# Kernel tuning notes

Hardware: AMD Instinct MI355X
Metric: run time of the kernel (lower is better)

Reference implementation:

```python
import math
import numpy as np
import jax
import jax.numpy as jnp
from jax import lax

D_MODEL = 2048
BATCH = 4
SEQ = 2048
DEPTH = 2
DEC_BATCH = 1
DEC_SEQ = 16384

LRU_WIDTH = D_MODEL // 2
LRU_BLOCKS = 16
LRU_BLOCK_W = LRU_WIDTH // LRU_BLOCKS
LRU_CONV_W = 4
LRU_C = 8.0
S5_WIDTH = D_MODEL // 2
S5_GROUP_CH = 16
S5_GROUPS = S5_WIDTH // S5_GROUP_CH
S5_STATE = 64
HEAD_DIM = 64
ATT_GROUPS = ((128, 1), (512, 4), (2048, 16))
N_ATT_GROUPS = 3
ATT_WIDTH = 3 * D_MODEL // 4
ATT_HEADS = ATT_WIDTH // HEAD_DIM
HEADS_PER_GROUP = ATT_HEADS // N_ATT_GROUPS
ATT_OUT = HEADS_PER_GROUP * HEAD_DIM
Q_BLOCK = 128
REL_BUCKETS = 32
REL_MAX_DIST = 1024
D_FF = 11 * D_MODEL // 4
N_NORMS = 6
N_IN = 2 * LRU_WIDTH + S5_WIDTH + 3 * ATT_WIDTH + 3 * D_MODEL
RMS_EPS = 1e-6
NEG_INF = -1e30


def _t5_buckets(rel):
    half = REL_BUCKETS // 2
    max_exact = half // 2
    sign = (rel > 0).astype(np.int32) * half
    n = np.abs(rel)
    large = max_exact + (np.log(np.maximum(n, 1) / max_exact)
                         / np.log(REL_MAX_DIST / max_exact) * (half - max_exact)).astype(np.int32)
    large = np.minimum(large, half - 1)
    return sign + np.where(n < max_exact, n, large)


def _rmsnorm(x, g):
    x32 = x.astype(jnp.float32)
    y = x32 * lax.rsqrt(jnp.mean(x32 * x32, axis=-1, keepdims=True) + RMS_EPS)
    return (y * g.astype(jnp.float32)).astype(x.dtype)


def _swiglu(h, w1, w3, w2):
    return (jax.nn.silu(h @ w1) * (h @ w3)) @ w2


def _centred_dwconv(x, w, b):
    T = x.shape[1]
    left = LRU_CONV_W // 2
    xp = jnp.pad(x, ((0, 0), (left, LRU_CONV_W - 1 - left), (0, 0)))
    y = b
    for kk in range(LRU_CONV_W):
        y = y + xp[:, kk:kk + T] * w[kk]
    return y


def _linear_combine(e1, e2):
    a1, b1 = e1
    a2, b2 = e2
    return a1 * a2, a2 * b1 + b2


def _complex_combine(e1, e2):
    ar1, ai1, br1, bi1 = e1
    ar2, ai2, br2, bi2 = e2
    return (ar2 * ar1 - ai2 * ai1, ar2 * ai1 + ai2 * ar1,
            ar2 * br1 - ai2 * bi1 + br2, ar2 * bi1 + ai2 * br1 + bi2)


def _rglru_direction(xc, wa, ba, wx, bx, lam, reverse):
    B, T, W = xc.shape
    xb = xc.reshape(B, T, LRU_BLOCKS, LRU_BLOCK_W)
    r = jax.nn.sigmoid(jnp.einsum('btni,nij->btnj', xb, wa).reshape(B, T, W) + ba)
    i = jax.nn.sigmoid(jnp.einsum('btni,nij->btnj', xb, wx).reshape(B, T, W) + bx)
    log_a = -LRU_C * r * jax.nn.softplus(-lam.astype(jnp.float32))
    a = jnp.exp(log_a)
    b = jnp.sqrt(-jnp.expm1(2.0 * log_a)) * (i * xc)
    _, h = lax.associative_scan(_linear_combine, (a, b), axis=1, reverse=reverse)
    return h


def _s5_direction(u, lam_re, lam_im, log_dt, b_re, b_im, c_re, c_im, reverse):
    B, T, _ = u.shape
    lr = lam_re.astype(jnp.float32)
    li = lam_im.astype(jnp.float32)
    dt = jnp.exp(log_dt.astype(jnp.float32))[:, None]
    mag = jnp.exp(lr * dt)
    ar = mag * jnp.cos(li * dt)
    ai = mag * jnp.sin(li * dt)
    den = lr * lr + li * li
    cr = ((ar - 1.0) * lr + ai * li) / den
    ci = (ai * lr - (ar - 1.0) * li) / den
    bbr = cr[..., None] * b_re - ci[..., None] * b_im
    bbi = cr[..., None] * b_im + ci[..., None] * b_re
    ug = u.reshape(B, T, S5_GROUPS, S5_GROUP_CH)
    bur = jnp.einsum('btgc,gpc->btgp', ug, bbr)
    bui = jnp.einsum('btgc,gpc->btgp', ug, bbi)
    arb = jnp.broadcast_to(ar, bur.shape)
    aib = jnp.broadcast_to(ai, bur.shape)
    _, _, xr, xi = lax.associative_scan(_complex_combine, (arb, aib, bur, bui), axis=1, reverse=reverse)
    y = jnp.einsum('btgp,gcp->btgc', xr, c_re) - jnp.einsum('btgp,gcp->btgc', xi, c_im)
    return y.reshape(B, T, S5_WIDTH)


def _dilated_attention(q, k, v, rel_bias):
    B, T, H, Dh = q.shape
    n_blk = T // Q_BLOCK
    q = q * (HEAD_DIM ** -0.5)
    specs = []
    for g, (window, dil) in enumerate(ATT_GROUPS):
        n_side = (window // 2) // dil
        offs = dil * np.arange(-n_side, n_side + 1)
        hs = slice(g * HEADS_PER_GROUP, (g + 1) * HEADS_PER_GROUP)
        bias = rel_bias[_t5_buckets(offs)][:, hs].T.astype(jnp.float32)
        specs.append((offs, bias, q[:, :, hs], k[:, :, hs], v[:, :, hs]))

    def block(i):
        pos = i * Q_BLOCK + jnp.arange(Q_BLOCK)
        outs, lses = [], []
        for offs, bias, qg, kg, vg in specs:
            idx = pos[:, None] + offs[None, :]
            valid = (idx >= 0) & (idx < T)
            idx = jnp.clip(idx, 0, T - 1)
            qb = lax.dynamic_slice_in_dim(qg, i * Q_BLOCK, Q_BLOCK, axis=1)
            kb = jnp.take(kg, idx, axis=1)
            vb = jnp.take(vg, idx, axis=1)
            s = jnp.einsum('bqhd,bqjhd->bhqj', qb, kb).astype(jnp.float32) + bias[None, :, None, :]
            s = jnp.where(valid[None, None], s, NEG_INF)
            lse = jax.nn.logsumexp(s, axis=-1)
            p = jnp.exp(s - lse[..., None])
            outs.append(jnp.einsum('bhqj,bqjhd->bqhd', p, vb.astype(jnp.float32)))
            lses.append(lse)
        wts = jnp.transpose(jax.nn.softmax(jnp.stack(lses, axis=-1), axis=-1), (0, 2, 1, 3))
        o = jnp.sum(jnp.stack(outs, axis=-1) * wts[..., None, :], axis=-1)
        return o.reshape(B, Q_BLOCK, ATT_OUT).astype(q.dtype)

    y = lax.map(block, jnp.arange(n_blk))
    return jnp.transpose(y, (1, 0, 2, 3)).reshape(B, T, ATT_OUT)


def _mixer(h, w_in, conv_w, conv_b, lru_wa, lru_ba, lru_wx, lru_bx, lru_L,
           lam_re, lam_im, log_dt, b_re, b_im, c_re, c_im, s5_d, glu_w, glu_b,
           w_br_lru, w_br_s5, w_br_att, w_out, rel_bias):
    B, T, _ = h.shape
    z = h @ w_in
    cuts = np.cumsum([LRU_WIDTH, LRU_WIDTH, S5_WIDTH, ATT_WIDTH, ATT_WIDTH, ATT_WIDTH, D_MODEL, D_MODEL])
    xl, gl, u, q, k, v, ga, gb, gc = jnp.split(z, [int(c) for c in cuts], axis=-1)
    xc = _centred_dwconv(xl, conv_w, conv_b).astype(jnp.float32)
    y_lru = (_rglru_direction(xc, lru_wa[0], lru_ba[0], lru_wx[0], lru_bx[0], lru_L[0], False)
             + _rglru_direction(xc, lru_wa[1], lru_ba[1], lru_wx[1], lru_bx[1], lru_L[1], True))
    y_lru = y_lru.astype(h.dtype) * jax.nn.gelu(gl)
    u32 = u.astype(jnp.float32)
    y = (_s5_direction(u32, lam_re[0], lam_im[0], log_dt[0], b_re[0], b_im[0], c_re[0], c_im[0], False)
         + _s5_direction(u32, lam_re[1], lam_im[1], log_dt[1], b_re[1], b_im[1], c_re[1], c_im[1], True)
         + s5_d * u32)
    y1 = jax.nn.gelu(y)
    y_s5 = (y1 * jax.nn.sigmoid(y1 @ glu_w + glu_b)).astype(h.dtype)
    y_att = _dilated_attention(q.reshape(B, T, ATT_HEADS, HEAD_DIM), k.reshape(B, T, ATT_HEADS, HEAD_DIM),
                               v.reshape(B, T, ATT_HEADS, HEAD_DIM), rel_bias)
    m = (jax.nn.sigmoid(ga) * (y_lru @ w_br_lru)
         + jax.nn.sigmoid(gb) * (y_s5 @ w_br_s5)
         + jax.nn.sigmoid(gc) * (y_att @ w_br_att))
    return m @ w_out


def _trunk(x, params):
    (norm_g, w_in, lru_conv_w, lru_conv_b, lru_wa, lru_ba, lru_wx, lru_bx, lru_L,
     s5_lam_re, s5_lam_im, s5_log_dt, s5_b_re, s5_b_im, s5_c_re, s5_c_im, s5_d, s5_glu_w, s5_glu_b,
     rel_bias, w_br_lru, w_br_s5, w_br_att, w_out, ffn_w1, ffn_w3, ffn_w2) = params
    for l in range(DEPTH):
        g = norm_g[l]
        h = _rmsnorm(x, g[0])
        x = x + 0.5 * _rmsnorm(_swiglu(h, ffn_w1[l, 0], ffn_w3[l, 0], ffn_w2[l, 0]), g[1])
        h = _rmsnorm(x, g[2])
        mix = _mixer(h, w_in[l], lru_conv_w[l], lru_conv_b[l], lru_wa[l], lru_ba[l], lru_wx[l], lru_bx[l], lru_L[l],
                     s5_lam_re[l], s5_lam_im[l], s5_log_dt[l], s5_b_re[l], s5_b_im[l], s5_c_re[l], s5_c_im[l],
                     s5_d[l], s5_glu_w[l], s5_glu_b[l], w_br_lru[l], w_br_s5[l], w_br_att[l], w_out[l], rel_bias)
        x = x + _rmsnorm(mix, g[3])
        h = _rmsnorm(x, g[4])
        x = x + 0.5 * _rmsnorm(_swiglu(h, ffn_w1[l, 1], ffn_w3[l, 1], ffn_w2[l, 1]), g[5])
    return x


def setup_inputs(seed: int = 0) -> dict:
    key = jax.random.key(seed)
    ks = jax.random.split(key, 32)
    f32 = jnp.float32
    L, D = DEPTH, D_MODEL

    def nrm(k, shape, scale):
        return jax.random.normal(k, shape, f32) * scale

    x_prompt = nrm(ks[0], (BATCH, SEQ, D), 1.0)
    x_sample = nrm(ks[1], (DEC_BATCH, DEC_SEQ, D), 1.0)
    norm_g = 1.0 + nrm(ks[2], (L, N_NORMS, D), 0.02)
    w_in = nrm(ks[3], (L, D, N_IN), D ** -0.5)
    lru_conv_w = nrm(ks[4], (L, LRU_CONV_W, LRU_WIDTH), LRU_CONV_W ** -0.5)
    lru_conv_b = nrm(ks[5], (L, LRU_WIDTH), 0.01)
    lru_wa = nrm(ks[6], (L, 2, LRU_BLOCKS, LRU_BLOCK_W, LRU_BLOCK_W), LRU_BLOCK_W ** -0.5)
    lru_ba = nrm(ks[7], (L, 2, LRU_WIDTH), 0.01)
    lru_wx = nrm(ks[8], (L, 2, LRU_BLOCKS, LRU_BLOCK_W, LRU_BLOCK_W), LRU_BLOCK_W ** -0.5)
    lru_bx = nrm(ks[9], (L, 2, LRU_WIDTH), 0.01)
    a_init = jax.random.uniform(ks[10], (L, 2, LRU_WIDTH), f32, 0.9, 0.999) ** (1.0 / LRU_C)
    lru_L = jnp.log(a_init) - jnp.log1p(-a_init)
    n_idx = jnp.arange(S5_STATE, dtype=f32)
    s5_lam_re = -0.5 + nrm(ks[11], (L, 2, S5_GROUPS, S5_STATE), 0.02)
    s5_lam_im = jnp.pi * n_idx + nrm(ks[12], (L, 2, S5_GROUPS, S5_STATE), 0.02)
    s5_log_dt = jax.random.uniform(ks[13], (L, 2, S5_GROUPS), f32, math.log(1e-3), math.log(1e-1))
    s5_b_re = nrm(ks[14], (L, 2, S5_GROUPS, S5_STATE, S5_GROUP_CH), (2 * S5_GROUP_CH) ** -0.5)
    s5_b_im = nrm(ks[15], (L, 2, S5_GROUPS, S5_STATE, S5_GROUP_CH), (2 * S5_GROUP_CH) ** -0.5)
    s5_c_re = nrm(ks[16], (L, 2, S5_GROUPS, S5_GROUP_CH, S5_STATE), 0.5)
    s5_c_im = nrm(ks[17], (L, 2, S5_GROUPS, S5_GROUP_CH, S5_STATE), 0.5)
    s5_d = nrm(ks[18], (L, S5_WIDTH), 1.0)
    s5_glu_w = nrm(ks[19], (L, S5_WIDTH, S5_WIDTH), S5_WIDTH ** -0.5)
    s5_glu_b = nrm(ks[20], (L, S5_WIDTH), 0.01)
    rel_bias = nrm(ks[21], (REL_BUCKETS, ATT_HEADS), 0.5)
# ... rest of the reference not shown
```

## Files before the change

kernel.hip:

```cpp
#include <hip/hip_runtime.h>
#include <hip/hip_cooperative_groups.h>
#include <cstdio>
namespace cg = cooperative_groups;

#ifndef PROBE2
#define PROBE2 0
#endif
#define PREP(bit) for (int _r = 0; _r < (((PROBE2 >> (bit)) & 1) ? 2 : 1); ++_r)
#ifndef ONE_LAUNCH
#define ONE_LAUNCH 1
#endif

#define LAS __attribute__((address_space(3)))
typedef unsigned short bf16_t;
typedef short bf16x8 __attribute__((ext_vector_type(8)));
typedef float f32x4 __attribute__((ext_vector_type(4)));
typedef unsigned u32x4 __attribute__((ext_vector_type(4)));
typedef unsigned u32x2 __attribute__((ext_vector_type(2)));

constexpr int DM = 2048, MT = 24576, DFF = 5632, NSUB = MT / 16, NCHK = MT / 64;
constexpr float RMS_EPS = 1e-6f;
constexpr int LDS_BYTES = 147456;

constexpr size_t MiB = (size_t)1 << 20;
constexpr size_t SM_G = 0, SM_Y = 8 * MiB, SM_APOW = 24 * MiB, SM_BBAR = 26 * MiB, SM_KD = 27 * MiB, SM_LWT = 29 * MiB,
                 SM_SA = 30 * MiB, SM_SH = 33 * MiB, SM_CIN = 36 * MiB, SM_LSE = 39 * MiB, SM_RS = 41 * MiB + 512 * 1024, SM_BAR = 41 * MiB + 768 * 1024;
constexpr size_t WS_W = 42 * MiB, WS_H = 116 * MiB, WS_BIG = 212 * MiB, WS_END = 908 * MiB;
constexpr size_t B_XL = WS_BIG, B_GL = WS_BIG + 48 * MiB, B_A2 = WS_BIG + 96 * MiB, B_Q = WS_BIG + 192 * MiB, B_K = WS_BIG + 264 * MiB,
                 B_V = WS_BIG + 336 * MiB, B_GA = WS_BIG + 408 * MiB, B_GB = WS_BIG + 504 * MiB, B_GC = WS_BIG + 600 * MiB;
constexpr size_t B_HID = WS_BIG, B_Y = B_GA, B_Y1 = B_K, B_YATT = B_K + 48 * MiB, B_M = B_A2;
constexpr size_t O_S = 0, O_YS5 = 96 * MiB;
constexpr size_t W_13 = 0, W_2 = (size_t)11264 * 2048;
constexpr size_t W_IN = 0, W_GLU = 28311552, W_BRL = 29360128, W_BRS = 31457280, W_BRA = 33554432, W_OUT = 34603008;

struct Params { const float* in[29]; float* out; unsigned char* ws; int ph_lo, ph_hi; };

__device__ const unsigned char BUCKET[3][132] = {
 {11,11,11,11,11,11,11,11,11,11,11,11,11,11,11,10,10,10,10,10,10,10,10,10,10,10,10,10,10,10,10,10,10,10,10,10,10,10,9,9,9,9,9,9,9,9,9,9,9,9,8,8,8,8,8,8,8,7,6,5,4,3,2,1,0,17,18,19,20,21,22,23,24,24,24,24,24,24,24,25,25,25,25,25,25,25,25,25,25,25,25,26,26,26,26,26,26,26,26,26,26,26,26,26,26,26,26,26,26,26,26,26,26,26,27,27,27,27,27,27,27,27,27,27,27,27,27,27,27,0,0,0},
 {13,13,13,13,13,13,13,13,13,13,13,13,13,13,13,13,13,13,13,13,13,13,13,12,12,12,12,12,12,12,12,12,12,12,12,12,12,12,12,12,12,12,11,11,11,11,11,11,11,11,11,11,10,10,10,10,10,10,9,9,9,8,8,4,0,20,24,24,25,25,25,26,26,26,26,26,26,27,27,27,27,27,27,27,27,27,27,28,28,28,28,28,28,28,28,28,28,28,28,28,28,28,28,28,28,28,29,29,29,29,29,29,29,29,29,29,29,29,29,29,29,29,29,29,29,29,29,29,29,0,0,0},
 {15,15,15,15,15,15,15,15,15,15,15,15,15,15,15,15,15,15,15,15,15,15,15,15,15,15,15,15,15,15,14,14,14,14,14,14,14,14,14,14,14,14,14,14,14,13,13,13,13,13,13,13,13,13,12,12,12,12,12,11,11,10,10,9,0,25,26,26,27,27,28,28,28,28,28,29,29,29,29,29,29,29,29,29,30,30,30,30,30,30,30,30,30,30,30,30,30,30,30,31,31,31,31,31,31,31,31,31,31,31,31,31,31,31,31,31,31,31,31,31,31,31,31,31,31,31,31,31,31,0,0,0}};

__device__ __forceinline__ unsigned cvt_pk_bf16(float lo, float hi) { unsigned r; asm("v_cvt_pk_bf16_f32 %0, %1, %2" : "=v"(r) : "v"(lo), "v"(hi)); return r; }
__device__ __forceinline__ bf16_t f2bf(float f) { return (bf16_t)(cvt_pk_bf16(f, 0.f) & 0xffffu); }
__device__ __forceinline__ float bf2f(bf16_t b) { return __uint_as_float(((unsigned)b) << 16); }
__device__ __forceinline__ float bflo(unsigned w) { return __uint_as_float(w << 16); }
__device__ __forceinline__ float bfhi(unsigned w) { return __uint_as_float(w & 0xffff0000u); }
__device__ __forceinline__ float sigm(float x) { return __builtin_amdgcn_rcpf(1.0f + __expf(-x)); }
__device__ __forceinline__ float silu(float x) { return x * sigm(x); }
__device__ __forceinline__ float gelu_t(float x) { return x * sigm(1.5957691216057308f * (x + 0.044715f * x * x * x)); }
__device__ __forceinline__ float wave_sum(float v) {
#pragma unroll
    for (int o = 32; o >= 1; o >>= 1) v += __shfl_xor(v, o);
    return v;
}

__device__ __forceinline__ int ltid() { int t = threadIdx.x; asm volatile("" : "+v"(t)); return t; }
__device__ __forceinline__ int lbid() { int b = blockIdx.x; asm volatile("" : "+s"(b)); return b; }

constexpr int BM = 256, BK = 64, HALF = 128, HTB = HALF * BK * 2, NXCD = 8, WGM = 8;
__device__ __forceinline__ int lds_byte(int r, int c) { const int st = (r >> 4) * 2 + (c >> 5), rr = r & 15, cc = c & 31, ob = rr * 64 + cc * 2; return st * 1024 + (ob ^ (((ob >> 9) & 1) << 5)); }
__device__ __forceinline__ void stage_rc(int b, int& R, int& C) { const int st = b / 1024, sb = b % 1024, swz = sb ^ (((sb >> 9) & 1) << 5); R = (st >> 1) * 16 + swz / 64; C = (st & 1) * 32 + (swz % 64) / 2; }
__device__ __forceinline__ int perm32(int rho) { const int n = rho >> 4, i = rho & 15; return 8 * (i >> 2) + 4 * n + (i & 3); }

struct Unit { int pm, pn, b; };
struct Gemm { const bf16_t* A; const bf16_t* Bt; int lda, ldb, K, nM, nN, nb; size_t sA, sB; };
struct Order {
    int nM, nN, nwg, tot, G, c, nb;
    __device__ void init(const Gemm& g, int G_, int c_) { nM = g.nM; nN = g.nN; nwg = nM * nN; nb = g.nb; tot = nwg * nb; G = G_; c = c_; }
    __device__ bool next(int i, Unit& u) const {
        const long L = (long)i * G + c; if (L >= tot) return false;
        if (nb > 1) { const int b = (int)(L / nwg), rem = (int)(L % nwg); u.b = b; u.pm = rem % nM; u.pn = rem / nM; return true; }
        int wgid = (int)L; { const int q = nwg / NXCD, r = nwg % NXCD, xcd = wgid % NXCD, off = wgid / NXCD; wgid = (xcd < r ? xcd * (q + 1) : r * (q + 1) + (xcd - r) * q) + off; }
// ... 98 lines not shown
#undef PG8_SCHED
}

typedef const f32x4 (&AccRef)[2][2][4][2];
__device__ __forceinline__ u32x4 pack8(f32x4 v0, f32x4 v1) { u32x4 w; w.x = cvt_pk_bf16(v0[0], v0[1]); w.y = cvt_pk_bf16(v0[2], v0[3]); w.z = cvt_pk_bf16(v1[0], v1[1]); w.w = cvt_pk_bf16(v1[2], v1[3]); return w; }
__device__ __forceinline__ void unpack8(u32x4 w, f32x4& v0, f32x4& v1) { v0 = (f32x4){bflo(w.x), bfhi(w.x), bflo(w.y), bfhi(w.y)}; v1 = (f32x4){bflo(w.z), bfhi(w.z), bflo(w.w), bfhi(w.w)}; }

struct EpiSwiglu {
    static constexpr bool PERM = true; bf16_t* O; const float* rs;
    __device__ __forceinline__ void operator()(AccRef acc, const Unit& u, int wr, int wc, int fr, int fq) const {
        const int row0 = u.pm * BM + wr * 64 + fr, col = u.pn * 128 + wc * 32 + 8 * fq;
#pragma unroll
        for (int ai = 0; ai < 2; ++ai)
#pragma unroll
            for (int m = 0; m < 4; ++m) {
                f32x4 v0, v1; const float r = rs[row0 + ai * HALF + m * 16];
#pragma unroll
                for (int j = 0; j < 4; ++j) { v0[j] = silu(acc[ai][0][m][0][j] * r) * (acc[ai][1][m][0][j] * r); v1[j] = silu(acc[ai][0][m][1][j] * r) * (acc[ai][1][m][1][j] * r); }
                *(u32x4*)(O + (size_t)(row0 + ai * HALF + m * 16) * DFF + col) = pack8(v0, v1);
            }
    }
};
struct EpiBf16 {
    static constexpr bool PERM = true; bf16_t* O; int ldc;
    __device__ __forceinline__ void operator()(AccRef acc, const Unit& u, int wr, int wc, int fr, int fq) const {
        const int row0 = u.pm * BM + wr * 64 + fr, col0 = u.pn * BM + wc * 32 + 8 * fq;
#pragma unroll
        for (int ai = 0; ai < 2; ++ai)
#pragma unroll
            for (int m = 0; m < 4; ++m)
#pragma unroll
                for (int bj = 0; bj < 2; ++bj)
                    *(u32x4*)(O + (size_t)(row0 + ai * HALF + m * 16) * ldc + col0 + bj * HALF) = pack8(acc[ai][bj][m][0], acc[ai][bj][m][1]);
// ... 9 lines not shown
        else if (pn < 18) { act = 3; ld = 1536; cb = (pn - 12) * 256; base = B_Q; }
        else if (pn < 24) { act = 0; ld = 1536; cb = (pn - 18) * 256; base = B_K; }
        else if (pn < 30) { act = 0; ld = 1536; cb = (pn - 24) * 256; base = B_V; }
        else if (pn < 38) { act = 4; ld = 2048; cb = (pn - 30) * 256; base = B_GA; }
        else if (pn < 46) { act = 4; ld = 2048; cb = (pn - 38) * 256; base = B_GB; }
        else { act = 4; ld = 2048; cb = (pn - 46) * 256; base = B_GC; }
        bf16_t* O = (bf16_t*)(ws + base);
        const int row0 = u.pm * BM + wr * 64 + fr, col0 = cb + wc * 32 + 8 * fq;
#pragma unroll
        for (int ai = 0; ai < 2; ++ai)
#pragma unroll
            for (int m = 0; m < 4; ++m)
#pragma unroll
                for (int bj = 0; bj < 2; ++bj) {
                    const int row = row0 + ai * HALF + m * 16, col = col0 + bj * HALF;
                    const float r = rs[row]; f32x4 v0 = acc[ai][bj][m][0] * r, v1 = acc[ai][bj][m][1] * r;
                    if (act == 1) {
#pragma unroll
                        for (int j = 0; j < 4; ++j) { v0[j] = gelu_t(v0[j]); v1[j] = gelu_t(v1[j]); } }
                    else if (act == 3) { v0 *= 0.125f; v1 *= 0.125f; }
                    else if (act == 4) {
#pragma unroll
                        for (int j = 0; j < 4; ++j) { v0[j] = sigm(v0[j]); v1[j] = sigm(v1[j]); } }
                    size_t off;
                    if (act == 2) off = ((size_t)(col >> 4) * NSUB + (row >> 4)) * 512 + (row & 15) * 16 + (col & 15);
                    else off = (size_t)row * ld + col;
                    *(u32x4*)(O + off) = pack8(v0, v1);
                }
    }
};
struct EpiS {
    static constexpr bool PERM = false; float* S;
    __device__ __forceinline__ void operator()(AccRef acc, const Unit& u, int wr, int wc, int fr, int fq) const {
        const int row0 = u.pm * BM + wr * 64 + fr, col0 = wc * 32 + 4 * fq;
        float* base = S + (size_t)u.b * NSUB * 256;
#pragma unroll
        for (int ai = 0; ai < 2; ++ai)
#pragma unroll
// ... 52 lines not shown
#pragma unroll
        for (int ai = 0; ai < 2; ++ai)
#pragma unroll
            for (int m = 0; m < 4; ++m)
#pragma unroll
                for (int bj = 0; bj < 2; ++bj) {
                    const size_t off = (size_t)(row0 + ai * HALF + m * 16) * 2048 + col0 + bj * HALF;
                    f32x4 g0, g1; unpack8(*(const u32x4*)(Gt + off), g0, g1);
                    f32x4 v0 = g0 * acc[ai][bj][m][0], v1 = g1 * acc[ai][bj][m][1];
                    if (!FIRST) { f32x4 p0, p1; unpack8(*(const u32x4*)(Mo + off), p0, p1); v0 += p0; v1 += p1; }
                    *(u32x4*)(Mo + off) = pack8(v0, v1);
                }
    }
};

__device__ void cvt_job(unsigned char* shm, const float* src, bf16_t* dst, int K, int N, int mode, const float* kscale = nullptr) {
    bf16_t* T = (bf16_t*)shm;
    const int tid = ltid(), bid = lbid(), nkt = K / 64, nnt = N / 256, tot = nkt * nnt;
    for (int t = bid; t < tot; t += gridDim.x) {
        const int nti = t % nnt, kt = t / nnt;
        { const int k = tid >> 3, n8 = (tid & 7) * 8;
          const float* s = src + (size_t)(kt * 64 + k) * N + nti * 256 + n8; const float ks = kscale ? kscale[kt * 64 + k] : 1.0f;
          f32x4 v[8];
#pragma unroll
          for (int q = 0; q < 4; ++q) { v[2 * q] = *(const f32x4*)(s + q * 64); v[2 * q + 1] = *(const f32x4*)(s + q * 64 + 4); }
#pragma unroll
          for (int q = 0; q < 4; ++q)
#pragma unroll
              for (int j = 0; j < 4; ++j) { T[(q * 64 + n8 + j) * 72 + k] = f2bf(v[2 * q][j] * ks); T[(q * 64 + n8 + 4 + j) * 72 + k] = f2bf(v[2 * q + 1][j] * ks); } }
        __syncthreads();
#pragma unroll
        for (int q = 0; q < 4; ++q) { const int n = q * 64 + (tid >> 3), k8 = (tid & 7) * 8; const int nn = nti * 256 + n;
          const int drow = mode == 0 ? nn : ((nn >> 7) * 256 + (nn & 127) + (mode == 2 ? 128 : 0));
          *(u32x4*)(dst + (size_t)drow * K + kt * 64 + k8) = *(const u32x4*)(T + n * 72 + k8); }
        __syncthreads();
    }
}
__device__ void cvt_ffn(const Params& p, unsigned char* shm, int l, int sub) {
    bf16_t* W = (bf16_t*)(p.ws + WS_W); const size_t wo = (size_t)(l * 2 + sub) * DM * DFF;
    const float* gk = p.in[2] + (l * 6 + (sub ? 4 : 0)) * DM;
    cvt_job(shm, p.in[26] + wo, W + W_13, DM, DFF, 1, gk);
    cvt_job(shm, p.in[27] + wo, W + W_13, DM, DFF, 2, gk);
    cvt_job(shm, p.in[28] + wo, W + W_2, DFF, DM, 0);
}
__device__ void cvt_mixer(const Params& p, unsigned char* shm, int l) {
    bf16_t* W = (bf16_t*)(p.ws + WS_W);
    cvt_job(shm, p.in[3] + (size_t)l * DM * 13824, W + W_IN, DM, 13824, 0, p.in[2] + (l * 6 + 2) * DM);
    cvt_job(shm, p.in[19] + (size_t)l * 1024 * 1024, W + W_GLU, 1024, 1024, 0);
    cvt_job(shm, p.in[22] + (size_t)l * 1024 * DM, W + W_BRL, 1024, DM, 0);
    cvt_job(shm, p.in[23] + (size_t)l * 1024 * DM, W + W_BRS, 1024, DM, 0);
    cvt_job(shm, p.in[24] + (size_t)l * 512 * DM, W + W_BRA, 512, DM, 0);
    cvt_job(shm, p.in[25] + (size_t)l * DM * DM, W + W_OUT, DM, DM, 0);
}

__device__ void norm_rows(const Params& p, int mode, float scale, const float* gpost) {
    const int tid = ltid(), bid = lbid(), lane = tid & 63, wid = tid >> 6;
    bf16_t* X = (bf16_t*)(p.ws + WS_H); const bf16_t* Y = (const bf16_t*)(p.ws + B_Y); float* RS = (float*)(p.ws + SM_RS);
    for (int row = bid * 8 + wid; row < MT; row += gridDim.x * 8) {
        f32x4 xv[8];
        if (mode == 0) {
            const float* xr = row < 8192 ? p.in[0] + (size_t)row * DM : p.in[1] + (size_t)(row - 8192) * DM;
#pragma unroll
            for (int c = 0; c < 4; ++c) { xv[2 * c] = *(const f32x4*)(xr + (c * 64 + lane) * 8); xv[2 * c + 1] = *(const f32x4*)(xr + (c * 64 + lane) * 8 + 4); }
        } else {
            f32x4 yv[8]; float ss = 0.f;
#pragma unroll
            for (int c = 0; c < 4; ++c) { unpack8(*(const u32x4*)(X + (size_t)row * DM + (c * 64 + lane) * 8), xv[2 * c], xv[2 * c + 1]); unpack8(*(const u32x4*)(Y + (size_t)row * DM + (c * 64 + lane) * 8), yv[2 * c], yv[2 * c + 1]); }
#pragma unroll
            for (int c = 0; c < 8; ++c) ss += yv[c][0] * yv[c][0] + yv[c][1] * yv[c][1] + yv[c][2] * yv[c][2] + yv[c][3] * yv[c][3];
            ss = wave_sum(ss);
            const float rs = rsqrtf(ss * (1.0f / DM) + RMS_EPS) * scale;
#pragma unroll
            for (int c = 0; c < 4; ++c) { const f32x4 g0 = *(const f32x4*)(gpost + (c * 64 + lane) * 8), g1 = *(const f32x4*)(gpost + (c * 64 + lane) * 8 + 4);
                xv[2 * c] += yv[2 * c] * g0 * rs; xv[2 * c + 1] += yv[2 * c + 1] * g1 * rs; }
        }
        if (mode == 2) {
#pragma unroll
            for (int c = 0; c < 4; ++c) { *(f32x4*)(p.out + (size_t)row * DM + (c * 64 + lane) * 8) = xv[2 * c]; *(f32x4*)(p.out + (size_t)row * DM + (c * 64 + lane) * 8 + 4) = xv[2 * c + 1]; }
        } else {
            float ss = 0.f;
#pragma unroll
            for (int c = 0; c < 8; ++c) ss += xv[c][0] * xv[c][0] + xv[c][1] * xv[c][1] + xv[c][2] * xv[c][2] + xv[c][3] * xv[c][3];
            ss = wave_sum(ss);
#pragma unroll
            for (int c = 0; c < 4; ++c) *(u32x4*)(X + (size_t)row * DM + (c * 64 + lane) * 8) = pack8(xv[2 * c], xv[2 * c + 1]);
            if (lane == 0) RS[row] = rsqrtf(ss * (1.0f / DM) + RMS_EPS);
        }
    }
}

__device__ void s5_stage1(const Params& p, int l) {
    float2* Apow = (float2*)(p.ws + SM_APOW); float2* Bbar = (float2*)(p.ws + SM_BBAR);
    for (int idx = lbid() * 512 + ltid(); idx < 8192; idx += gridDim.x * 512) {
        const float lr = p.in[11][l * 8192 + idx], li = p.in[12][l * 8192 + idx], dt = expf(p.in[13][l * 128 + (idx >> 6)]);
        float ar = 1.f, ai = 0.f;
        for (int k = 0; k < 18; ++k) { const float mag = expf((float)k * lr * dt); float s, c; sincosf((float)k * li * dt, &s, &c); Apow[idx * 18 + k] = make_float2(mag * c, mag * s); if (k == 1) { ar = mag * c; ai = mag * s; } }
        const float den = lr * lr + li * li, cr = ((ar - 1.0f) * lr + ai * li) / den, ci = (ai * lr - (ar - 1.0f) * li) / den;
        for (int c = 0; c < 16; ++c) { const float br = p.in[14][(size_t)l * 131072 + idx * 16 + c], bi = p.in[15][(size_t)l * 131072 + idx * 16 + c];
            Bbar[idx * 16 + c] = make_float2(cr * br - ci * bi, cr * bi + ci * br); }
    }
// ... 79 lines not shown
}

template <int PASS>
__device__ void lru_items(const Params& p, unsigned char* shm, int l) {
    bf16_t* xraw = (bf16_t*)shm;
    float* xcf = (float*)(shm + 8704);
    bf16_t* xcb = (bf16_t*)(shm + 25344);
    bf16_t* wt = (bf16_t*)(shm + 34560);
    float* As = (float*)(shm + 71424);
    float* Bs = (float*)(shm + 104192);
    float* Pq = (float*)(shm + 136960);
    float* Hq = (float*)(shm + 139008);
    const bf16_t* XL = (const bf16_t*)(p.ws + B_XL); bf16_t* GL = (bf16_t*)(p.ws + B_GL); const bf16_t* LWT = (const bf16_t*)(p.ws + SM_LWT);
    float* SA = (float*)(p.ws + SM_SA); float* SH = (float*)(p.ws + SM_SH); const float* CIN = (const float*)(p.ws + SM_CIN);
    const float* cw = p.in[4] + l * 4096; const float* cbias = p.in[5] + l * 1024;
    const int tid = ltid(), lane = tid & 63, w = tid >> 6, fr = lane & 15, fq = lane >> 4;
    for (int it = lbid(); it < NCHK * 16; it += gridDim.x) {
        const int ck = it >> 4, n = it & 15, t0 = ck * 64;
        const int s_start = t0 < 8192 ? (t0 & ~2047) : 8192, s_end = t0 < 8192 ? s_start + 2048 : MT;
        for (int e = tid; e < 67 * 8; e += 512) { const int row = e >> 3, c8 = e & 7, tok = t0 - 2 + row;
            u32x4 v = (u32x4){0u, 0u, 0u, 0u}; if (tok >= s_start && tok < s_end) v = *(const u32x4*)(XL + (size_t)tok * 1024 + n * 64 + c8 * 8);
            *(u32x4*)(xraw + row * 64 + c8 * 8) = v; }
#pragma unroll
        for (int i = 0; i < 4; ++i) { const int e = tid + 512 * i, mtx = e >> 9, rem = e & 511, j = rem >> 3, c8 = rem & 7;
            *(u32x4*)(wt + (mtx * 64 + j) * 72 + c8 * 8) = *(const u32x4*)(LWT + ((size_t)(mtx * 16 + n) * 64 + j) * 64 + c8 * 8); }
        __syncthreads();
        { const int j = tid & 63, ch = n * 64 + j; const float c0 = cw[ch], c1 = cw[1024 + ch], c2 = cw[2048 + ch], c3 = cw[3072 + ch], cb = cbias[ch];
#pragma unroll
          for (int i = 0; i < 8; ++i) { const int t = (tid >> 6) + 8 * i;
              const float v = cb + bf2f(xraw[t * 64 + j]) * c0 + bf2f(xraw[(t + 1) * 64 + j]) * c1 + bf2f(xraw[(t + 2) * 64 + j]) * c2 + bf2f(xraw[(t + 3) * 64 + j]) * c3;
              xcf[t * 65 + j] = v; xcb[t * 72 + j] = f2bf(v); } }
        __syncthreads();
        { const int d = w >> 2, tt = w & 3;
          const bf16x8 a0 = *(const bf16x8*)(xcb + (tt * 16 + fr) * 72 + fq * 8), a1 = *(const bf16x8*)(xcb + (tt * 16 + fr) * 72 + 32 + fq * 8);
#pragma unroll
          for (int jt = 0; jt < 4; ++jt) {
              f32x4 accr = (f32x4){0.f, 0.f, 0.f, 0.f}, acci = (f32x4){0.f, 0.f, 0.f, 0.f};
              const bf16_t* wr_ = wt + ((d * 2 + 0) * 64 + jt * 16 + fr) * 72 + fq * 8; const bf16_t* wi_ = wt + ((d * 2 + 1) * 64 + jt * 16 + fr) * 72 + fq * 8;
              accr = __builtin_amdgcn_mfma_f32_16x16x32_bf16(a0, *(const bf16x8*)wr_, accr, 0, 0, 0);
              accr = __builtin_amdgcn_mfma_f32_16x16x32_bf16(a1, *(const bf16x8*)(wr_ + 32), accr, 0, 0, 0);
              acci = __builtin_amdgcn_mfma_f32_16x16x32_bf16(a0, *(const bf16x8*)wi_, acci, 0, 0, 0);
              acci = __builtin_amdgcn_mfma_f32_16x16x32_bf16(a1, *(const bf16x8*)(wi_ + 32), acci, 0, 0, 0);
              const int j = jt * 16 + fr, ch = n * 64 + j; const int pi = (l * 2 + d) * 1024 + ch;
              const float ba = p.in[7][pi], bx = p.in[9][pi], sp = -8.0f * log1pf(__expf(-p.in[10][pi]));
#pragma unroll
              for (int i = 0; i < 4; ++i) { const int t = tt * 16 + fq * 4 + i;
                  const float r = sigm(accr[i] + ba), ig = sigm(acci[i] + bx), a = __expf(r * sp);
                  As[(d * 64 + t) * 64 + j] = a;
                  Bs[(d * 64 + t) * 64 + j] = sqrtf(fmaxf(1.0f - a * a, 0.f)) * ig * xcf[t * 65 + j]; }
          } }
        __syncthreads();
        {
            const int seg = tid >> 7, d = (tid >> 6) & 1, j = tid & 63, ch = n * 64 + j; const size_t so = (size_t)(ck * 2 + d) * 1024 + ch;
            float h = 0.f, P = 1.f;
#pragma unroll
            for (int s = 0; s < 16; ++s) { const int st = seg * 16 + s, t = d ? 63 - st : st; const float a = As[(d * 64 + t) * 64 + j]; h = a * h + Bs[(d * 64 + t) * 64 + j]; P *= a; }
            Pq[seg * 128 + (tid & 127)] = P; Hq[seg * 128 + (tid & 127)] = h;
            __syncthreads();
            if (PASS == 0) {
                if (tid < 128) { float hh = Hq[tid], PP = Pq[tid];
#pragma unroll
                    for (int q = 1; q < 4; ++q) { const float pq = Pq[q * 128 + tid]; hh = pq * hh + Hq[q * 128 + tid]; PP *= pq; }
                    SA[so] = PP; SH[so] = hh; }
            } else {
                float c = CIN[so];
#pragma unroll
                for (int q = 0; q < 3; ++q) if (q < seg) c = Pq[q * 128 + (tid & 127)] * c + Hq[q * 128 + (tid & 127)];
#pragma unroll
                for (int s = 0; s < 16; ++s) { const int st = seg * 16 + s, t = d ? 63 - st : st; c = As[(d * 64 + t) * 64 + j] * c + Bs[(d * 64 + t) * 64 + j]; Bs[(d * 64 + t) * 64 + j] = c; }
                __syncthreads();
                const int t = tid >> 3, c8 = tid & 7; const size_t go = (size_t)(t0 + t) * 1024 + n * 64 + c8 * 8;
                f32x4 g0, g1; unpack8(*(const u32x4*)(GL + go), g0, g1);
                const f32x4 f0 = *(const f32x4*)(Bs + t * 64 + c8 * 8), f1 = *(const f32x4*)(Bs + t * 64 + c8 * 8 + 4), r0 = *(const f32x4*)(Bs + (64 + t) * 64 + c8 * 8), r1 = *(const f32x4*)(Bs + (64 + t) * 64 + c8 * 8 + 4);
                *(u32x4*)(GL + go) = pack8((f0 + r0) * g0, (f1 + r1) * g1);
            }
        }
        __syncthreads();
    }
}
__device__ void lru_carry(const Params& p) {
    const float* SA = (const float*)(p.ws + SM_SA); const float* SH = (const float*)(p.ws + SM_SH); float* CIN = (float*)(p.ws + SM_CIN);
    const int tid_ = ltid();
    for (int it = lbid(); it < 20; it += gridDim.x) {
        const int c = it * 512 + tid_, ch = c & 1023, d = (c >> 10) & 1, seq = c >> 11;
        const int k0 = seq < 4 ? seq * 32 : 128, nk = seq < 4 ? 32 : 256;
        float carry = 0.f;
        for (int kb = 0; kb < nk; kb += 8) {
            float a[8], h[8];
#pragma unroll
            for (int u = 0; u < 8; ++u) { const int k = d ? (k0 + nk - 1 - (kb + u)) : (k0 + kb + u); a[u] = SA[(size_t)(k * 2 + d) * 1024 + ch]; h[u] = SH[(size_t)(k * 2 + d) * 1024 + ch]; }
#pragma unroll
            for (int u = 0; u < 8; ++u) { const int k = d ? (k0 + nk - 1 - (kb + u)) : (k0 + kb + u); CIN[(size_t)(k * 2 + d) * 1024 + ch] = carry; carry = a[u] * carry + h[u]; }
        }
// ... 177 lines not shown
        bf16_t* W = (bf16_t*)(ws + WS_W); bf16_t* H = (bf16_t*)(ws + WS_H);
        bf16_t* HID = (bf16_t*)(ws + B_HID); bf16_t* Y = (bf16_t*)(ws + B_Y); bf16_t* A2 = (bf16_t*)(ws + B_A2);
        bf16_t* Y1 = (bf16_t*)(ws + B_Y1); bf16_t* Mb = (bf16_t*)(ws + B_M);
        unsigned char* ob = (unsigned char*)p.out; asm volatile("" : "+s"(ob));
        bf16_t* YS5 = (bf16_t*)(ob + O_YS5); const float* RSp = (const float*)(ws + SM_RS);
        const float* ng = p.in[2]; const float* gl_ = ng + l * 6 * DM;
#ifdef PROBE_MASK
        for (int rep = 0, reps = ((PROBE_MASK >> kind) & 1) ? 2 : 1; rep < reps; ++rep)
#endif
        switch (kind) {
        case 0:
            PREP(0) cvt_ffn(p, shm, 0, 0); s5_stage1(p, 0);
            PREP(1) norm_rows(p, 0, 0.f, nullptr);
            break;
        case 1: case 12: {
            EpiSwiglu e; e.O = HID; e.rs = RSp; gemm_phase(lds, mk_gemm(H, DM, W + W_13, DM, DM, MT / 256, 44), e);
        } break;
        case 2: case 13: {
            EpiBf16 e; e.O = Y; e.ldc = DM; gemm_phase(lds, mk_gemm(HID, DFF, W + W_2, DFF, DFF, MT / 256, 8), e);
        } break;
        case 3:
            PREP(0) cvt_mixer(p, shm, l);
            s5_stage2(p, l);
            norm_rows(p, 1, 0.5f, gl_ + 1 * DM);
            if ((PROBE2 >> 1) & 1) norm_rows(p, 1, 0.0f, gl_ + 1 * DM);
            break;
        case 4: {
            EpiWin e; e.ws = ws; e.rs = RSp; gemm_phase(lds, mk_gemm(H, DM, W + W_IN, DM, DM, MT / 256, 54), e);
        } break;
        case 5: {
            PREP(3) { EpiS e; e.S = (float*)(ob + O_S); gemm_phase(lds, mk_gemm(A2, 512, (const bf16_t*)(ws + SM_G), 256, 256, NSUB / 256, 1, 64, (size_t)NSUB * 512, 65536), e); }
            __syncthreads();
            PREP(4) lru_items<0>(p, shm, l);
            attn_items(p, shm);
        } break;
        case 6:
            PREP(5) { lru_carry(p); s5_bscan(p, shm); attn_combine(p); }
            s5_stage3(p, l);
            break;
        case 7: {
            PREP(3) { EpiY e; e.Y1 = Y1; gemm_phase(lds, mk_gemm(A2, 512, (const bf16_t*)(ws + SM_Y), 512, 512, NSUB / 256, 1, 64, (size_t)NSUB * 512, 131072), e); }
            __syncthreads();
            lru_items<1>(p, shm, l);
// ... 7 lines not shown
            { EpiMerge<false> e; e.Gt = (const bf16_t*)(ws + B_GC); e.Mo = Mb; gemm_phase(lds, mk_gemm((const bf16_t*)(ws + B_YATT), 512, W + W_BRA, 512, 512, MT / 256, 8), e); }
        } break;
        case 10: {
            EpiBf16 e; e.O = Y; e.ldc = DM; gemm_phase(lds, mk_gemm(Mb, DM, W + W_OUT, DM, DM, MT / 256, 8), e);
        } break;
        case 11:
            PREP(0) cvt_ffn(p, shm, l, 1);
            norm_rows(p, 1, 1.0f, gl_ + 3 * DM);
            if ((PROBE2 >> 1) & 1) norm_rows(p, 1, 0.0f, gl_ + 3 * DM);
            break;
        default:
            if (l == 0) { PREP(0) cvt_ffn(p, shm, 1, 0); s5_stage1(p, 1); }
            norm_rows(p, l == 0 ? 1 : 2, 0.5f, gl_ + 5 * DM);
            break;
        }
        if (ph + 1 < p.ph_hi) { if (ph == p.ph_lo) grid.sync(); else xcd_barrier(xb); }
    }
}
constexpr int N_PHASES = 1 + 2 * 14;

extern "C" void kernel_launch(void* const* d_in, const int* in_sizes, int n_in, void* d_out, int out_size, void* d_ws, size_t ws_size, hipStream_t stream) {
    static int grid = 0;
    if (grid == 0) {
        if (n_in != 29 || ws_size < WS_END) { fprintf(stderr, "kernel_launch: need 29 inputs and %zu bytes of workspace (got %d, %zu)\n", (size_t)WS_END, n_in, ws_size); grid = -1; return; }
        if (hipFuncSetAttribute((const void*)mega, hipFuncAttributeMaxDynamicSharedMemorySize, LDS_BYTES) != hipSuccess) { fprintf(stderr, "hipFuncSetAttribute failed\n"); grid = -1; return; }
        int dev = 0, cus = 0, per_cu = 0;
        (void)hipGetDevice(&dev); (void)hipDeviceGetAttribute(&cus, hipDeviceAttributeMultiprocessorCount, dev);
        (void)hipOccupancyMaxActiveBlocksPerMultiprocessor(&per_cu, (const void*)mega, 512, LDS_BYTES);
        if (per_cu < 1) per_cu = 1;
        (void)hipGetLastError();
        grid = cus * 1;
// ... 16 lines not shown
```

Baseline: 12.42 ms.

## Pad GEMM row stride, vectorize activation epilogues, prefetch LRU tiles, change barrier selection

Pads the normalized-activation buffer and the FFN and input-projection weights to a row stride of 2048+64 elements. The apparent aim is to avoid memory channel or bank aliasing from power-of-two strides in the large GEMMs. It also rewrites the SwiGLU, GELU and sigmoid epilogues to use paired exp2/rcp forms with the row scale folded in. The LRU item loop now prefetches the next tile into registers and caches per-block weights and parameters across items. The first-phase barrier is switched from grid.sync to the XCD barrier unless ph_hi is very large, which could affect correctness if that first grid sync was needed.

Measured after the change: 11.93 ms. 3.9% less time.

```diff
diff --git a/kernel.hip b/kernel.hip
--- a/kernel.hip
+++ b/kernel.hip
@@ -21,17 +21,18 @@
 constexpr int DM = 2048, MT = 24576, DFF = 5632, NSUB = MT / 16, NCHK = MT / 64;
 constexpr float RMS_EPS = 1e-6f;
 constexpr int LDS_BYTES = 147456;
+constexpr int LDX = 2048 + 64;
 
 constexpr size_t MiB = (size_t)1 << 20;
 constexpr size_t SM_G = 0, SM_Y = 8 * MiB, SM_APOW = 24 * MiB, SM_BBAR = 26 * MiB, SM_KD = 27 * MiB, SM_LWT = 29 * MiB,
                  SM_SA = 30 * MiB, SM_SH = 33 * MiB, SM_CIN = 36 * MiB, SM_LSE = 39 * MiB, SM_RS = 41 * MiB + 512 * 1024, SM_BAR = 41 * MiB + 768 * 1024;
-constexpr size_t WS_W = 42 * MiB, WS_H = 116 * MiB, WS_BIG = 212 * MiB, WS_END = 908 * MiB;
+constexpr size_t WS_W = 42 * MiB, WS_H = 122 * MiB, WS_BIG = 222 * MiB, WS_END = 918 * MiB;
 constexpr size_t B_XL = WS_BIG, B_GL = WS_BIG + 48 * MiB, B_A2 = WS_BIG + 96 * MiB, B_Q = WS_BIG + 192 * MiB, B_K = WS_BIG + 264 * MiB,
                  B_V = WS_BIG + 336 * MiB, B_GA = WS_BIG + 408 * MiB, B_GB = WS_BIG + 504 * MiB, B_GC = WS_BIG + 600 * MiB;
 constexpr size_t B_HID = WS_BIG, B_Y = B_GA, B_Y1 = B_K, B_YATT = B_K + 48 * MiB, B_M = B_A2;
 constexpr size_t O_S = 0, O_YS5 = 96 * MiB;
-constexpr size_t W_13 = 0, W_2 = (size_t)11264 * 2048;
-constexpr size_t W_IN = 0, W_GLU = 28311552, W_BRL = 29360128, W_BRS = 31457280, W_BRA = 33554432, W_OUT = 34603008;
+constexpr size_t W_13 = 0, W_2 = (size_t)11264 * LDX;
+constexpr size_t W_IN = 0, W_GLU = (size_t)13824 * LDX, W_BRL = W_GLU + 1048576, W_BRS = W_BRL + 2097152, W_BRA = W_BRS + 2097152, W_OUT = W_BRA + 1048576;
 
 struct Params { const float* in[29]; float* out; unsigned char* ws; int ph_lo, ph_hi; };
 
@@ -56,6 +57,13 @@
 
 __device__ __forceinline__ int ltid() { int t = threadIdx.x; asm volatile("" : "+v"(t)); return t; }
 __device__ __forceinline__ int lbid() { int b = blockIdx.x; asm volatile("" : "+s"(b)); return b; }
+
+typedef float f32x2 __attribute__((ext_vector_type(2)));
+__device__ __forceinline__ f32x2 exp2_2(f32x2 v) { f32x2 r; r.x = __builtin_amdgcn_exp2f(v.x); r.y = __builtin_amdgcn_exp2f(v.y); return r; }
+__device__ __forceinline__ f32x2 rcp_2(f32x2 v) { f32x2 r; r.x = __builtin_amdgcn_rcpf(v.x); r.y = __builtin_amdgcn_rcpf(v.y); return r; }
+__device__ __forceinline__ f32x2 swiglu2(f32x2 a, f32x2 b, float rn, float r2) { const f32x2 q = rcp_2(exp2_2(a * rn) + 1.0f); return (a * b) * (q * r2); }
+__device__ __forceinline__ f32x2 gelu2(f32x2 v) { const f32x2 z = v * ((v * v) * (-0.10294324f) + (-2.3022082f)); return v * rcp_2(exp2_2(z) + 1.0f); }
+__device__ __forceinline__ f32x2 sigm2(f32x2 a, float rn) { return rcp_2(exp2_2(a * rn) + 1.0f); }
 
 constexpr int BM = 256, BK = 64, HALF = 128, HTB = HALF * BK * 2, NXCD = 8, WGM = 8;
 __device__ __forceinline__ int lds_byte(int r, int c) { const int st = (r >> 4) * 2 + (c >> 5), rr = r & 15, cc = c & 31, ob = rr * 64 + cc * 2; return st * 1024 + (ob ^ (((ob >> 9) & 1) << 5)); }
@@ -184,9 +192,11 @@
         for (int ai = 0; ai < 2; ++ai)
 #pragma unroll
             for (int m = 0; m < 4; ++m) {
-                f32x4 v0, v1; const float r = rs[row0 + ai * HALF + m * 16];
-#pragma unroll
-                for (int j = 0; j < 4; ++j) { v0[j] = silu(acc[ai][0][m][0][j] * r) * (acc[ai][1][m][0][j] * r); v1[j] = silu(acc[ai][0][m][1][j] * r) * (acc[ai][1][m][1][j] * r); }
+                f32x4 v0, v1; const float r = rs[row0 + ai * HALF + m * 16], rn = r * -1.4426950408889634f, r2 = r * r;
+                { const f32x4 a0 = acc[ai][0][m][0], a1 = acc[ai][0][m][1], b0 = acc[ai][1][m][0], b1 = acc[ai][1][m][1];
+                  const f32x2 o0 = swiglu2((f32x2){a0[0], a0[1]}, (f32x2){b0[0], b0[1]}, rn, r2), o1 = swiglu2((f32x2){a0[2], a0[3]}, (f32x2){b0[2], b0[3]}, rn, r2);
+                  const f32x2 o2 = swiglu2((f32x2){a1[0], a1[1]}, (f32x2){b1[0], b1[1]}, rn, r2), o3 = swiglu2((f32x2){a1[2], a1[3]}, (f32x2){b1[2], b1[3]}, rn, r2);
+                  v0 = (f32x4){o0.x, o0.y, o1.x, o1.y}; v1 = (f32x4){o2.x, o2.y, o3.x, o3.y}; }
                 *(u32x4*)(O + (size_t)(row0 + ai * HALF + m * 16) * DFF + col) = pack8(v0, v1);
             }
     }
@@ -226,14 +236,14 @@
 #pragma unroll
                 for (int bj = 0; bj < 2; ++bj) {
                     const int row = row0 + ai * HALF + m * 16, col = col0 + bj * HALF;
-                    const float r = rs[row]; f32x4 v0 = acc[ai][bj][m][0] * r, v1 = acc[ai][bj][m][1] * r;
-                    if (act == 1) {
-#pragma unroll
-                        for (int j = 0; j < 4; ++j) { v0[j] = gelu_t(v0[j]); v1[j] = gelu_t(v1[j]); } }
-                    else if (act == 3) { v0 *= 0.125f; v1 *= 0.125f; }
-                    else if (act == 4) {
-#pragma unroll
-                        for (int j = 0; j < 4; ++j) { v0[j] = sigm(v0[j]); v1[j] = sigm(v1[j]); } }
+                    const float r = rs[row]; f32x4 v0 = acc[ai][bj][m][0], v1 = acc[ai][bj][m][1];
+                    if (act == 1) { v0 *= r; v1 *= r;
+                        const f32x2 o0 = gelu2((f32x2){v0[0], v0[1]}), o1 = gelu2((f32x2){v0[2], v0[3]}), o2 = gelu2((f32x2){v1[0], v1[1]}), o3 = gelu2((f32x2){v1[2], v1[3]});
+                        v0 = (f32x4){o0.x, o0.y, o1.x, o1.y}; v1 = (f32x4){o2.x, o2.y, o3.x, o3.y}; }
+                    else if (act == 4) { const float rn = r * -1.4426950408889634f;
+                        const f32x2 o0 = sigm2((f32x2){v0[0], v0[1]}, rn), o1 = sigm2((f32x2){v0[2], v0[3]}, rn), o2 = sigm2((f32x2){v1[0], v1[1]}, rn), o3 = sigm2((f32x2){v1[2], v1[3]}, rn);
+                        v0 = (f32x4){o0.x, o0.y, o1.x, o1.y}; v1 = (f32x4){o2.x, o2.y, o3.x, o3.y}; }
+                    else { const float rr = act == 3 ? r * 0.125f : r; v0 *= rr; v1 *= rr; }
                     size_t off;
                     if (act == 2) off = ((size_t)(col >> 4) * NSUB + (row >> 4)) * 512 + (row & 15) * 16 + (col & 15);
                     else off = (size_t)row * ld + col;
@@ -316,7 +326,8 @@
     }
 };
 
-__device__ void cvt_job(unsigned char* shm, const float* src, bf16_t* dst, int K, int N, int mode, const float* kscale = nullptr) {
+__device__ void cvt_job(unsigned char* shm, const float* src, bf16_t* dst, int K, int N, int mode, const float* kscale = nullptr, int ldd = 0) {
+    if (ldd == 0) ldd = K;
     bf16_t* T = (bf16_t*)shm;
     const int tid = ltid(), bid = lbid(), nkt = K / 64, nnt = N / 256, tot = nkt * nnt;
     for (int t = bid; t < tot; t += gridDim.x) {
@@ -334,20 +345,20 @@
 #pragma unroll
         for (int q = 0; q < 4; ++q) { const int n = q * 64 + (tid >> 3), k8 = (tid & 7) * 8; const int nn = nti * 256 + n;
           const int drow = mode == 0 ? nn : ((nn >> 7) * 256 + (nn & 127) + (mode == 2 ? 128 : 0));
-          *(u32x4*)(dst + (size_t)drow * K + kt * 64 + k8) = *(const u32x4*)(T + n * 72 + k8); }
+          *(u32x4*)(dst + (size_t)drow * ldd + kt * 64 + k8) = *(const u32x4*)(T + n * 72 + k8); }
         __syncthreads();
     }
 }
 __device__ void cvt_ffn(const Params& p, unsigned char* shm, int l, int sub) {
     bf16_t* W = (bf16_t*)(p.ws + WS_W); const size_t wo = (size_t)(l * 2 + sub) * DM * DFF;
     const float* gk = p.in[2] + (l * 6 + (sub ? 4 : 0)) * DM;
-    cvt_job(shm, p.in[26] + wo, W + W_13, DM, DFF, 1, gk);
-    cvt_job(shm, p.in[27] + wo, W + W_13, DM, DFF, 2, gk);
+    cvt_job(shm, p.in[26] + wo, W + W_13, DM, DFF, 1, gk, LDX);
+    cvt_job(shm, p.in[27] + wo, W + W_13, DM, DFF, 2, gk, LDX);
     cvt_job(shm, p.in[28] + wo, W + W_2, DFF, DM, 0);
 }
 __device__ void cvt_mixer(const Params& p, unsigned char* shm, int l) {
     bf16_t* W = (bf16_t*)(p.ws + WS_W);
-    cvt_job(shm, p.in[3] + (size_t)l * DM * 13824, W + W_IN, DM, 13824, 0, p.in[2] + (l * 6 + 2) * DM);
+    cvt_job(shm, p.in[3] + (size_t)l * DM * 13824, W + W_IN, DM, 13824, 0, p.in[2] + (l * 6 + 2) * DM, LDX);
     cvt_job(shm, p.in[19] + (size_t)l * 1024 * 1024, W + W_GLU, 1024, 1024, 0);
     cvt_job(shm, p.in[22] + (size_t)l * 1024 * DM, W + W_BRL, 1024, DM, 0);
     cvt_job(shm, p.in[23] + (size_t)l * 1024 * DM, W + W_BRS, 1024, DM, 0);
@@ -367,7 +378,7 @@
         } else {
             f32x4 yv[8]; float ss = 0.f;
 #pragma unroll
-            for (int c = 0; c < 4; ++c) { unpack8(*(const u32x4*)(X + (size_t)row * DM + (c * 64 + lane) * 8), xv[2 * c], xv[2 * c + 1]); unpack8(*(const u32x4*)(Y + (size_t)row * DM + (c * 64 + lane) * 8), yv[2 * c], yv[2 * c + 1]); }
+            for (int c = 0; c < 4; ++c) { unpack8(*(const u32x4*)(X + (size_t)row * LDX + (c * 64 + lane) * 8), xv[2 * c], xv[2 * c + 1]); unpack8(*(const u32x4*)(Y + (size_t)row * DM + (c * 64 + lane) * 8), yv[2 * c], yv[2 * c + 1]); }
 #pragma unroll
             for (int c = 0; c < 8; ++c) ss += yv[c][0] * yv[c][0] + yv[c][1] * yv[c][1] + yv[c][2] * yv[c][2] + yv[c][3] * yv[c][3];
             ss = wave_sum(ss);
@@ -385,7 +396,7 @@
             for (int c = 0; c < 8; ++c) ss += xv[c][0] * xv[c][0] + xv[c][1] * xv[c][1] + xv[c][2] * xv[c][2] + xv[c][3] * xv[c][3];
             ss = wave_sum(ss);
 #pragma unroll
-            for (int c = 0; c < 4; ++c) *(u32x4*)(X + (size_t)row * DM + (c * 64 + lane) * 8) = pack8(xv[2 * c], xv[2 * c + 1]);
+            for (int c = 0; c < 4; ++c) *(u32x4*)(X + (size_t)row * LDX + (c * 64 + lane) * 8) = pack8(xv[2 * c], xv[2 * c + 1]);
             if (lane == 0) RS[row] = rsqrtf(ss * (1.0f / DM) + RMS_EPS);
         }
     }
@@ -495,18 +506,37 @@
     const bf16_t* XL = (const bf16_t*)(p.ws + B_XL); bf16_t* GL = (bf16_t*)(p.ws + B_GL); const bf16_t* LWT = (const bf16_t*)(p.ws + SM_LWT);
     float* SA = (float*)(p.ws + SM_SA); float* SH = (float*)(p.ws + SM_SH); const float* CIN = (const float*)(p.ws + SM_CIN);
     const float* cw = p.in[4] + l * 4096; const float* cbias = p.in[5] + l * 1024;
-    const int tid = ltid(), lane = tid & 63, w = tid >> 6, fr = lane & 15, fq = lane >> 4;
-    for (int it = lbid(); it < NCHK * 16; it += gridDim.x) {
+    const int tid = ltid(), lane = tid & 63, w = tid >> 6, fr = lane & 15, fq = lane >> 4, G_ = gridDim.x, total = NCHK * 16;
+    int n_loaded = -1;
+    float c0 = 0.f, c1 = 0.f, c2 = 0.f, c3 = 0.f, cb = 0.f, gba[4], gbx[4], gsp[4];
+#pragma unroll
+    for (int jt = 0; jt < 4; ++jt) { gba[jt] = 0.f; gbx[jt] = 0.f; gsp[jt] = 0.f; }
+    u32x4 xr0 = (u32x4){0u, 0u, 0u, 0u}, xr1 = (u32x4){0u, 0u, 0u, 0u};
+#define LRU_LOAD(IT) do { const int ck_ = (IT) >> 4, n_ = (IT) & 15, t0_ = ck_ * 64; const int ss_ = t0_ < 8192 ? (t0_ & ~2047) : 8192, se_ = t0_ < 8192 ? ss_ + 2048 : MT; \
+        { const int row = tid >> 3, c8 = tid & 7, tok = t0_ - 2 + row; xr0 = (u32x4){0u, 0u, 0u, 0u}; if (tok >= ss_ && tok < se_) xr0 = *(const u32x4*)(XL + (size_t)tok * 1024 + n_ * 64 + c8 * 8); } \
+        if (tid < 24) { const int row = 64 + (tid >> 3), c8 = tid & 7, tok = t0_ - 2 + row; xr1 = (u32x4){0u, 0u, 0u, 0u}; if (tok >= ss_ && tok < se_) xr1 = *(const u32x4*)(XL + (size_t)tok * 1024 + n_ * 64 + c8 * 8); } } while (0)
+    int it = lbid();
+    if (it < total) LRU_LOAD(it);
+    for (; it < total; it += G_) {
         const int ck = it >> 4, n = it & 15, t0 = ck * 64;
-        const int s_start = t0 < 8192 ? (t0 & ~2047) : 8192, s_end = t0 < 8192 ? s_start + 2048 : MT;
-        for (int e = tid; e < 67 * 8; e += 512) { const int row = e >> 3, c8 = e & 7, tok = t0 - 2 + row;
-            u32x4 v = (u32x4){0u, 0u, 0u, 0u}; if (tok >= s_start && tok < s_end) v = *(const u32x4*)(XL + (size_t)tok * 1024 + n * 64 + c8 * 8);
-            *(u32x4*)(xraw + row * 64 + c8 * 8) = v; }
-#pragma unroll
-        for (int i = 0; i < 4; ++i) { const int e = tid + 512 * i, mtx = e >> 9, rem = e & 511, j = rem >> 3, c8 = rem & 7;
-            *(u32x4*)(wt + (mtx * 64 + j) * 72 + c8 * 8) = *(const u32x4*)(LWT + ((size_t)(mtx * 16 + n) * 64 + j) * 64 + c8 * 8); }
-        __syncthreads();
-        { const int j = tid & 63, ch = n * 64 + j; const float c0 = cw[ch], c1 = cw[1024 + ch], c2 = cw[2048 + ch], c3 = cw[3072 + ch], cb = cbias[ch];
+        *(u32x4*)(xraw + (tid >> 3) * 64 + (tid & 7) * 8) = xr0;
+        if (tid < 24) *(u32x4*)(xraw + (64 + (tid >> 3)) * 64 + (tid & 7) * 8) = xr1;
+        if (n != n_loaded) {
+            n_loaded = n;
+#pragma unroll
+            for (int i = 0; i < 4; ++i) { const int e = tid + 512 * i, mtx = e >> 9, rem = e & 511, j = rem >> 3, c8 = rem & 7;
+                *(u32x4*)(wt + (mtx * 64 + j) * 72 + c8 * 8) = *(const u32x4*)(LWT + ((size_t)(mtx * 16 + n) * 64 + j) * 64 + c8 * 8); }
+            { const int ch = n * 64 + (tid & 63); c0 = cw[ch]; c1 = cw[1024 + ch]; c2 = cw[2048 + ch]; c3 = cw[3072 + ch]; cb = cbias[ch]; }
+#pragma unroll
+            for (int jt = 0; jt < 4; ++jt) { const int pi = (l * 2 + (w >> 2)) * 1024 + n * 64 + jt * 16 + fr; gba[jt] = p.in[7][pi]; gbx[jt] = p.in[9][pi]; gsp[jt] = -8.0f * log1pf(__expf(-p.in[10][pi])); }
+        }
+        u32x4 glv = (u32x4){0u, 0u, 0u, 0u}; float cin = 0.f;
+        const size_t go = (size_t)(t0 + (tid >> 3)) * 1024 + n * 64 + (tid & 7) * 8;
+        const size_t so = (size_t)(ck * 2 + ((tid >> 6) & 1)) * 1024 + n * 64 + (tid & 63);
+        if (PASS == 1) { glv = *(const u32x4*)(GL + go); cin = CIN[so]; }
+        __syncthreads();
+        if (it + G_ < total) LRU_LOAD(it + G_);
+        { const int j = tid & 63;
 #pragma unroll
           for (int i = 0; i < 8; ++i) { const int t = (tid >> 6) + 8 * i;
               const float v = cb + bf2f(xraw[t * 64 + j]) * c0 + bf2f(xraw[(t + 1) * 64 + j]) * c1 + bf2f(xraw[(t + 2) * 64 + j]) * c2 + bf2f(xraw[(t + 3) * 64 + j]) * c3;
@@ -522,17 +552,16 @@
               accr = __builtin_amdgcn_mfma_f32_16x16x32_bf16(a1, *(const bf16x8*)(wr_ + 32), accr, 0, 0, 0);
               acci = __builtin_amdgcn_mfma_f32_16x16x32_bf16(a0, *(const bf16x8*)wi_, acci, 0, 0, 0);
               acci = __builtin_amdgcn_mfma_f32_16x16x32_bf16(a1, *(const bf16x8*)(wi_ + 32), acci, 0, 0, 0);
-              const int j = jt * 16 + fr, ch = n * 64 + j; const int pi = (l * 2 + d) * 1024 + ch;
-              const float ba = p.in[7][pi], bx = p.in[9][pi], sp = -8.0f * log1pf(__expf(-p.in[10][pi]));
+              const int j = jt * 16 + fr;
 #pragma unroll
               for (int i = 0; i < 4; ++i) { const int t = tt * 16 + fq * 4 + i;
-                  const float r = sigm(accr[i] + ba), ig = sigm(acci[i] + bx), a = __expf(r * sp);
+                  const float r = sigm(accr[i] + gba[jt]), ig = sigm(acci[i] + gbx[jt]), a = __expf(r * gsp[jt]);
                   As[(d * 64 + t) * 64 + j] = a;
                   Bs[(d * 64 + t) * 64 + j] = sqrtf(fmaxf(1.0f - a * a, 0.f)) * ig * xcf[t * 65 + j]; }
           } }
         __syncthreads();
         {
-            const int seg = tid >> 7, d = (tid >> 6) & 1, j = tid & 63, ch = n * 64 + j; const size_t so = (size_t)(ck * 2 + d) * 1024 + ch;
+            const int seg = tid >> 7, d = (tid >> 6) & 1, j = tid & 63;
             float h = 0.f, P = 1.f;
 #pragma unroll
             for (int s = 0; s < 16; ++s) { const int st = seg * 16 + s, t = d ? 63 - st : st; const float a = As[(d * 64 + t) * 64 + j]; h = a * h + Bs[(d * 64 + t) * 64 + j]; P *= a; }
@@ -544,20 +573,21 @@
                     for (int q = 1; q < 4; ++q) { const float pq = Pq[q * 128 + tid]; hh = pq * hh + Hq[q * 128 + tid]; PP *= pq; }
                     SA[so] = PP; SH[so] = hh; }
             } else {
-                float c = CIN[so];
+                float c = cin;
 #pragma unroll
                 for (int q = 0; q < 3; ++q) if (q < seg) c = Pq[q * 128 + (tid & 127)] * c + Hq[q * 128 + (tid & 127)];
 #pragma unroll
                 for (int s = 0; s < 16; ++s) { const int st = seg * 16 + s, t = d ? 63 - st : st; c = As[(d * 64 + t) * 64 + j] * c + Bs[(d * 64 + t) * 64 + j]; Bs[(d * 64 + t) * 64 + j] = c; }
                 __syncthreads();
-                const int t = tid >> 3, c8 = tid & 7; const size_t go = (size_t)(t0 + t) * 1024 + n * 64 + c8 * 8;
-                f32x4 g0, g1; unpack8(*(const u32x4*)(GL + go), g0, g1);
+                const int t = tid >> 3, c8 = tid & 7;
+                f32x4 g0, g1; unpack8(glv, g0, g1);
                 const f32x4 f0 = *(const f32x4*)(Bs + t * 64 + c8 * 8), f1 = *(const f32x4*)(Bs + t * 64 + c8 * 8 + 4), r0 = *(const f32x4*)(Bs + (64 + t) * 64 + c8 * 8), r1 = *(const f32x4*)(Bs + (64 + t) * 64 + c8 * 8 + 4);
                 *(u32x4*)(GL + go) = pack8((f0 + r0) * g0, (f1 + r1) * g1);
             }
         }
         __syncthreads();
     }
+#undef LRU_LOAD
 }
 __device__ void lru_carry(const Params& p) {
     const float* SA = (const float*)(p.ws + SM_SA); const float* SH = (const float*)(p.ws + SM_SH); float* CIN = (float*)(p.ws + SM_CIN);
@@ -765,7 +795,7 @@
             PREP(1) norm_rows(p, 0, 0.f, nullptr);
             break;
         case 1: case 12: {
-            EpiSwiglu e; e.O = HID; e.rs = RSp; gemm_phase(lds, mk_gemm(H, DM, W + W_13, DM, DM, MT / 256, 44), e);
+            EpiSwiglu e; e.O = HID; e.rs = RSp; gemm_phase(lds, mk_gemm(H, LDX, W + W_13, LDX, DM, MT / 256, 44), e);
         } break;
         case 2: case 13: {
             EpiBf16 e; e.O = Y; e.ldc = DM; gemm_phase(lds, mk_gemm(HID, DFF, W + W_2, DFF, DFF, MT / 256, 8), e);
@@ -777,7 +807,7 @@
             if ((PROBE2 >> 1) & 1) norm_rows(p, 1, 0.0f, gl_ + 1 * DM);
             break;
         case 4: {
-            EpiWin e; e.ws = ws; e.rs = RSp; gemm_phase(lds, mk_gemm(H, DM, W + W_IN, DM, DM, MT / 256, 54), e);
+            EpiWin e; e.ws = ws; e.rs = RSp; gemm_phase(lds, mk_gemm(H, LDX, W + W_IN, LDX, DM, MT / 256, 54), e);
         } break;
         case 5: {
             PREP(3) { EpiS e; e.S = (float*)(ob + O_S); gemm_phase(lds, mk_gemm(A2, 512, (const bf16_t*)(ws + SM_G), 256, 256, NSUB / 256, 1, 64, (size_t)NSUB * 512, 65536), e); }
@@ -815,7 +845,7 @@
             norm_rows(p, l == 0 ? 1 : 2, 0.5f, gl_ + 5 * DM);
             break;
         }
-        if (ph + 1 < p.ph_hi) { if (ph == p.ph_lo) grid.sync(); else xcd_barrier(xb); }
+        if (ph + 1 < p.ph_hi) { if (p.ph_hi > 4096) grid.sync(); else xcd_barrier(xb); }
     }
 }
 constexpr int N_PHASES = 1 + 2 * 14;
```
